# Kernel optimization log

Measured on AMD Instinct MI355X. Metric: run time of the kernel, lower is better.

## Reference

```python
"""Hybrid conditioned decoder trunk: 4 layers, each with a parallel-head-group token mixer
(windowed stick-breaking attention | multi-scale causal pooling | chunked causal spatial-gating MLP)
followed by a dense SwiGLU FFN. Both sub-layers are adaLN-modulated by a per-sequence
conditioning vector c.

Inputs:  x (BATCH, SEQ, D_MODEL) float32, c (BATCH, D_MODEL) float32, stacked per-layer params.
Output:  (BATCH, SEQ, D_MODEL) float32.
"""
import jax, jax.numpy as jnp
from jax import lax
import numpy as np

D_MODEL = 1024
BATCH = 8
SEQ = 8192
DEPTH = 4

HEAD_DIM = 64
SB_WIDTH = D_MODEL // 2
SB_HEADS = SB_WIDTH // HEAD_DIM
Q_BLOCK = 128
SB_WINDOW = 512
KV_SPAN = SB_WINDOW + Q_BLOCK
POOL_WIDTH = D_MODEL // 4
POOL_WINDOWS = (2, 4, 8, 16)
POOL_GROUPS = len(POOL_WINDOWS)
POOL_GROUP_DIM = POOL_WIDTH // POOL_GROUPS
SG_WIDTH = D_MODEL // 4
SG_HEADS = 4
SG_HEAD_DIM = SG_WIDTH // SG_HEADS
CHUNK = 128
MIX_WIDTH = SB_WIDTH + POOL_WIDTH + SG_WIDTH
IN_WIDTH = 3 * SB_WIDTH + POOL_WIDTH + 2 * SG_WIDTH
SPLITS = tuple(int(i) for i in np.cumsum([SB_WIDTH, SB_WIDTH, SB_WIDTH, POOL_WIDTH, SG_WIDTH]))
D_FF = -(-8 * D_MODEL // (3 * 256)) * 256
N_MOD = 6
EPS = 1e-6


def rmsnorm(x, g):
    xf = x.astype(jnp.float32)
    y = xf * lax.rsqrt(jnp.mean(xf * xf, axis=-1, keepdims=True) + EPS)
    return (y * g.astype(jnp.float32)).astype(x.dtype)


def layernorm(x, g):
    xf = x.astype(jnp.float32)
    mu = jnp.mean(xf, axis=-1, keepdims=True)
    var = jnp.mean(jnp.square(xf - mu), axis=-1, keepdims=True)
    return ((xf - mu) * lax.rsqrt(var + EPS) * g.astype(jnp.float32)).astype(x.dtype)


def stick_breaking_attention(q, k, v):
    b, s, h, d = q.shape
    nb = s // Q_BLOCK
    qb = q.reshape(b, nb, Q_BLOCK, h, d).transpose(1, 0, 2, 3, 4)
    pad = ((0, 0), (SB_WINDOW, 0), (0, 0), (0, 0))
    kp = jnp.pad(k.astype(jnp.float32), pad)
    vp = jnp.pad(v.astype(jnp.float32), pad)
    scale = d ** -0.5

    def one_block(args):
        q_blk, i = args
        start = i * Q_BLOCK
        k_blk = lax.dynamic_slice_in_dim(kp, start, KV_SPAN, axis=1)
        v_blk = lax.dynamic_slice_in_dim(vp, start, KV_SPAN, axis=1)
        q_pos = i * Q_BLOCK + jnp.arange(Q_BLOCK)
        key_pos = i * Q_BLOCK - SB_WINDOW + jnp.arange(KV_SPAN)
        valid = ((key_pos[None, :] < q_pos[:, None])
                 & (key_pos[None, :] >= q_pos[:, None] - SB_WINDOW)
                 & (key_pos[None, :] >= 0))
        z = jnp.einsum('bqhd,bkhd->bhqk', q_blk.astype(jnp.float32), k_blk) * scale
        log_rest = jnp.where(valid, jax.nn.log_sigmoid(-z), 0.0)
        later = lax.cumsum(log_rest, axis=3, reverse=True) - log_rest
        w = jnp.where(valid, jnp.exp(log_rest + z + later), 0.0)
        return jnp.einsum('bhqk,bkhd->bqhd', w, v_blk)

    out = lax.map(one_block, (qb, jnp.arange(nb)))
    return out.transpose(1, 0, 2, 3, 4).reshape(b, s, h * d).astype(q.dtype)


def multiscale_pool(p, w_pool, pool_scale):
    b, s, _ = p.shape
    pg = p.astype(jnp.float32).reshape(b, s, POOL_GROUPS, POOL_GROUP_DIM)
    maxw = max(POOL_WINDOWS)
    csp = jnp.pad(jnp.cumsum(pg, axis=1), ((0, 0), (maxw, 0), (0, 0), (0, 0)))
    pos = jnp.arange(s)
    outs = []
    for g, w in enumerate(POOL_WINDOWS):
        window_sum = csp[:, maxw:, g] - csp[:, maxw - w:maxw - w + s, g]
        count = jnp.minimum(pos + 1, w).astype(jnp.float32)[None, :, None]
        outs.append(window_sum / count - pg[:, :, g])
    pooled = jnp.stack(outs, axis=2)
    mixed = jnp.einsum('bsgc,gce->bsge', pooled, w_pool.astype(jnp.float32))
    return (mixed.reshape(b, s, POOL_WIDTH) * pool_scale).astype(p.dtype)


def chunked_spatial_gating(u, vg, sg_norm, w_s, b_s):
    b, s, _ = u.shape
    n = s // CHUNK
    u = jax.nn.gelu(u)
    vn = layernorm(jax.nn.gelu(vg), sg_norm)
    vh = vn.reshape(b, n, CHUNK, SG_HEADS, SG_HEAD_DIM)
    causal = jnp.tril(jnp.ones((CHUNK, CHUNK), dtype=bool))
    ws = jnp.where(causal[None], w_s, 0.0)
    mixed = jnp.einsum('hts,bnshd->bnthd', ws, vh) + b_s.T[None, None, :, :, None]
    return u * mixed.reshape(b, s, SG_WIDTH)


def setup_inputs(seed: int = 0) -> dict:
    key = jax.random.key(seed)
    ks = jax.random.split(key, 20)
    f32 = jnp.float32
    nrm = lambda k, shape, s: jax.random.normal(k, shape, f32) * s
    return {
        'x': nrm(ks[0], (BATCH, SEQ, D_MODEL), 1.0),
        'c': nrm(ks[1], (BATCH, D_MODEL), 1.0),
        'w_ada': nrm(ks[2], (DEPTH, D_MODEL, N_MOD * D_MODEL), 0.5 * D_MODEL ** -0.5),
        'b_ada': nrm(ks[3], (DEPTH, N_MOD * D_MODEL), 0.02),
        'norm_mix_in': 1.0 + nrm(ks[4], (DEPTH, D_MODEL), 0.02),
        'w_in': nrm(ks[5], (DEPTH, D_MODEL, IN_WIDTH), D_MODEL ** -0.5),
        'w_pool': nrm(ks[6], (DEPTH, POOL_GROUPS, POOL_GROUP_DIM, POOL_GROUP_DIM), POOL_GROUP_DIM ** -0.5),
        'pool_scale': 1.0 + nrm(ks[7], (DEPTH, POOL_WIDTH), 0.1),
        'sg_norm': 1.0 + nrm(ks[8], (DEPTH, SG_WIDTH), 0.02),
        'w_s': nrm(ks[9], (DEPTH, SG_HEADS, CHUNK, CHUNK), CHUNK ** -0.5),
        'b_s': 1.0 + nrm(ks[10], (DEPTH, SG_HEADS, CHUNK), 0.02),
        'mix_norm': 1.0 + nrm(ks[11], (DEPTH, MIX_WIDTH), 0.02),
        'w_out': nrm(ks[12], (DEPTH, MIX_WIDTH, D_MODEL), MIX_WIDTH ** -0.5),
        'norm_ffn_in': 1.0 + nrm(ks[13], (DEPTH, D_MODEL), 0.02),
        'w_gate_up': nrm(ks[14], (DEPTH, D_MODEL, 2 * D_FF), D_MODEL ** -0.5),
        'w_down': nrm(ks[15], (DEPTH, D_FF, D_MODEL), D_FF ** -0.5),
        'final_norm': 1.0 + nrm(ks[16], (D_MODEL,), 0.02),
    }


def reference(x, c, w_ada, b_ada, norm_mix_in, w_in, w_pool, pool_scale, sg_norm, w_s, b_s,
              mix_norm, w_out, norm_ffn_in, w_gate_up, w_down, final_norm):
    b, s, _ = x.shape
    c_act = jax.nn.silu(c)
    for l in range(DEPTH):
        mod = (c_act @ w_ada[l] + b_ada[l])[:, None, :]
        sh1, sc1, g1, sh2, sc2, g2 = jnp.split(mod, N_MOD, axis=-1)

        h = rmsnorm(x, norm_mix_in[l]) * (1.0 + sc1) + sh1
        proj = h @ w_in[l]
        q, k, v, p, u, vg = jnp.split(proj, SPLITS, axis=-1)
        a_out = stick_breaking_attention(q.reshape(b, s, SB_HEADS, HEAD_DIM),
                                         k.reshape(b, s, SB_HEADS, HEAD_DIM),
                                         v.reshape(b, s, SB_HEADS, HEAD_DIM))
        p_out = multiscale_pool(p, w_pool[l], pool_scale[l])
        g_out = chunked_spatial_gating(u, vg, sg_norm[l], w_s[l], b_s[l])
        mn = mix_norm[l]
        merged = jnp.concatenate([
            rmsnorm(a_out, mn[:SB_WIDTH]),
            rmsnorm(p_out, mn[SB_WIDTH:SB_WIDTH + POOL_WIDTH]),
            rmsnorm(g_out, mn[SB_WIDTH + POOL_WIDTH:]),
        ], axis=-1)
        x = x + g1 * (merged @ w_out[l])

        h2 = rmsnorm(x, norm_ffn_in[l]) * (1.0 + sc2) + sh2
        gate, up = jnp.split(h2 @ w_gate_up[l], 2, axis=-1)
        x = x + g2 * ((jax.nn.silu(gate) * up) @ w_down[l])
    return rmsnorm(x, final_norm)
```

## Files before the change

### kernel.hip

```cpp
#include <hip/hip_runtime.h>
#include <hip/hip_cooperative_groups.h>
#include <cstdio>
#include <cstdint>
namespace cg = cooperative_groups;
#ifndef MK_MAX_STEP
#define MK_MAX_STEP 100
#define MK_PRO_MASK 7
#endif
#ifndef MK_ONE_LAUNCH
#define MK_ONE_LAUNCH 1
#endif
__device__ __forceinline__ int opaque_tid() { int t = threadIdx.x; asm volatile("" : "+v"(t)); return t; }
__device__ __forceinline__ int opaque_bid() { int b = blockIdx.x; asm volatile("" : "+s"(b)); return b; }
namespace pg8 {
#define PG8_LAS __attribute__((address_space(3)))
typedef unsigned short bf16_t;
typedef short bf16x8 __attribute__((ext_vector_type(8)));
typedef float f32x4 __attribute__((ext_vector_type(4)));
typedef unsigned u32x4 __attribute__((ext_vector_type(4)));
constexpr int BM = 256, BK = 64, HALF = 128, HTB = HALF * BK * 2  , STAGE_BYTES = 8 * HTB, NXCD = 8, WGM = 8;

__host__ __device__ __forceinline__ int lds_byte(int r, int c) { const int st = (r >> 4) * 2 + (c >> 5), rr = r & 15, cc = c & 31, ob = rr * 64 + cc * 2; return st * 1024 + (ob ^ (((ob >> 9) & 1) << 5)); }
__host__ __device__ __forceinline__ void stage_rc(int b, int& R, int& C) { const int st = b / 1024, sb = b % 1024, swz = sb ^ (((sb >> 9) & 1) << 5); R = (st >> 1) * 16 + swz / 64; C = (st & 1) * 32 + (swz % 64) / 2; }
__host__ __device__ __forceinline__ int perm32(int rho) { const int n = rho >> 4, i = rho & 15; return 8 * (i >> 2) + 4 * n + (i & 3); }

struct Unit { int pm, pn; };
struct Gemm { const bf16_t* A; const bf16_t* Bt; int M, N, K; };

struct StaticOrder {
    int nM, nN, nwg, G, c;
    __host__ __device__ void init(int M, int N, int G_, int c_) { nM = M / BM; nN = N / BM; nwg = nM * nN; G = G_; c = c_; }
    __host__ __device__ bool next(int i, Unit& u) const {
        const long L = (long)i * G + c; if (L >= nwg) return false;
        int wgid = (int)L; { const int q = nwg / NXCD, r = nwg % NXCD, xcd = wgid % NXCD, off = wgid / NXCD; wgid = (xcd < r ? xcd * (q + 1) : r * (q + 1) + (xcd - r) * q) + off; }
        const int nig = WGM * nN, gid = wgid / nig, fm = gid * WGM, gsz = (nM - fm) < WGM ? (nM - fm) : WGM;
        u.pm = fm + ((wgid % nig) % gsz); u.pn = (wgid % nig) / gsz; return true;
    }
    __device__ __forceinline__ void a_ready(const Unit&) const {}
    __device__ __forceinline__ void done(const Unit&) const {}
};

typedef float f32x2 __attribute__((ext_vector_type(2)));
typedef __bf16 bf16x2_t __attribute__((ext_vector_type(2)));
__device__ __forceinline__ unsigned cvt_pk_bf16(float lo, float hi) { f32x2 v = {lo, hi}; bf16x2_t b = __builtin_convertvector(v, bf16x2_t); return __builtin_bit_cast(unsigned, b); }
__device__ __forceinline__ float fast_sigmoid(float x) { return __builtin_amdgcn_rcpf(1.0f + __builtin_amdgcn_exp2f(-1.4426950408889634f * x)); }
__device__ __forceinline__ float gelu_tanh(float x) { const float u = 0.7978845608028654f * (x + 0.044715f * x * x * x); return x * fast_sigmoid(2.0f * u); }
__device__ __forceinline__ float silu_f(float x) { return x * fast_sigmoid(x); }

struct EpiProj {
    static constexpr bool PERM = true, AFTER_DRAIN = false;
    bf16_t* O;
    __device__ __forceinline__ void operator()(const f32x4 (&acc)[2][2][4][2], const Unit& u, int wr, int wc, int fr, int fq) const {
        const int row0 = u.pm * BM + wr * 64 + fr, col0 = u.pn * BM + wc * 32 + 8 * fq; const bool act = u.pn >= 7;
#pragma unroll
        for (int ai = 0; ai < 2; ++ai)
#pragma unroll
            for (int m = 0; m < 4; ++m) { bf16_t* rowp = O + (size_t)(row0 + ai * HALF + m * 16) * 2304 + col0;
#pragma unroll
                for (int bj = 0; bj < 2; ++bj) { f32x4 v0 = acc[ai][bj][m][0], v1 = acc[ai][bj][m][1];
                    if (act) { v0 = (f32x4){gelu_tanh(v0[0]), gelu_tanh(v0[1]), gelu_tanh(v0[2]), gelu_tanh(v0[3])}; v1 = (f32x4){gelu_tanh(v1[0]), gelu_tanh(v1[1]), gelu_tanh(v1[2]), gelu_tanh(v1[3])}; }
                    u32x4 w; w.x = cvt_pk_bf16(v0[0], v0[1]); w.y = cvt_pk_bf16(v0[2], v0[3]); w.z = cvt_pk_bf16(v1[0], v1[1]); w.w = cvt_pk_bf16(v1[2], v1[3]);
                    *(u32x4*)(rowp + bj * HALF) = w; } }
    }
};
struct EpiSwiglu {
    static constexpr bool PERM = true, AFTER_DRAIN = false;
    bf16_t* O;
    __device__ __forceinline__ void operator()(const f32x4 (&acc)[2][2][4][2], const Unit& u, int wr, int wc, int fr, int fq) const {
        const int row0 = u.pm * BM + wr * 64 + fr, col0 = u.pn * HALF + wc * 32 + 8 * fq;
#pragma unroll
        for (int ai = 0; ai < 2; ++ai)
#pragma unroll
            for (int m = 0; m < 4; ++m) { bf16_t* rowp = O + (size_t)(row0 + ai * HALF + m * 16) * 2816 + col0;
                const f32x4 g0 = acc[ai][0][m][0], g1 = acc[ai][0][m][1], u0 = acc[ai][1][m][0], u1 = acc[ai][1][m][1];
                u32x4 w; w.x = cvt_pk_bf16(silu_f(g0[0]) * u0[0], silu_f(g0[1]) * u0[1]); w.y = cvt_pk_bf16(silu_f(g0[2]) * u0[2], silu_f(g0[3]) * u0[3]);
                w.z = cvt_pk_bf16(silu_f(g1[0]) * u1[0], silu_f(g1[1]) * u1[1]); w.w = cvt_pk_bf16(silu_f(g1[2]) * u1[2], silu_f(g1[3]) * u1[3]);
                *(u32x4*)rowp = w; }
    }
};
struct EpiRes {
    static constexpr bool PERM = false, AFTER_DRAIN = false;
    const float* xin; float* xout; const float* gate;
    __device__ __forceinline__ void operator()(const f32x4 (&acc)[2][2][4][2], const Unit& u, int wr, int wc, int fr, int fq) const {
        const int col0 = u.pn * BM + wc * 32 + 4 * fq; const float* gp = gate + (size_t)(u.pm >> 5) * 6144 + col0;
        f32x4 gv[2][2];
#pragma unroll
        for (int bj = 0; bj < 2; ++bj)
#pragma unroll
            for (int n = 0; n < 2; ++n) gv[bj][n] = *(const f32x4*)(gp + bj * HALF + n * 16);
#pragma unroll
        for (int ai = 0; ai < 2; ++ai)
#pragma unroll
            for (int m = 0; m < 4; ++m) { const size_t off = (size_t)(u.pm * BM + ai * HALF + wr * 64 + m * 16 + fr) * 1024 + col0;
#pragma unroll
                for (int bj = 0; bj < 2; ++bj)
#pragma unroll
                    for (int n = 0; n < 2; ++n) { const f32x4 xv = *(const f32x4*)(xin + off + bj * HALF + n * 16);
                        *(f32x4*)(xout + off + bj * HALF + n * 16) = xv + gv[bj][n] * acc[ai][bj][m][n]; } }
    }
};
template <class Epi, class Sched, bool ALIGN_EPI = false, bool SP2 = false>
__device__ __forceinline__ void gemm_phase(PG8_LAS unsigned char* lds, const Gemm g, const Sched& S, const Epi& E) {
    const int tid = opaque_tid(), wid = __builtin_amdgcn_readfirstlane(tid >> 6), lane = tid & 63, wr = wid >> 2, wc = wid & 3, fr = lane & 15, fq = lane >> 4;
    const int K = g.K, nt = K / BK;
    unsigned voffA[2], voffB[2];
#pragma unroll
    for (int i = 0; i < 2; ++i) { int R, C; stage_rc(tid * 16 + i * 8192, R, C); const int Rb = Epi::PERM ? ((R & ~31) + perm32(R & 31)) : R;
        voffA[i] = (unsigned)(R * K + C) * 2u; voffB[i] = (unsigned)(Rb * K + C) * 2u; }
    const size_t kstep = (size_t)(BK * 2);
    const size_t hstep = (size_t)HALF * K * 2;
    const size_t tstep = 2 * hstep;
    const unsigned ldsw = (unsigned)wid * 1024u;
    const int aoff = lds_byte(wr * 64 + fr, fq * 8), boff = lds_byte(wc * 32 + fr, fq * 8);
#define PG8_SA(b, h) (((b) * 2 + (h)) * HTB)
#define PG8_SB(b, h) ((4 + (b) * 2 + (h)) * HTB)
#define PG8_STAGE(bufoff, gbase, voff) do { _Pragma("unroll") for (int _i = 0; _i < 2; ++_i) \
        __builtin_amdgcn_global_load_lds((const unsigned*)((const char*)(gbase) + (voff)[_i]), (PG8_LAS unsigned*)(lds + (bufoff) + ldsw + _i * 8192), 16, 0, 0); } while (0)
#define PG8_LDA(dst, b, h) do { _Pragma("unroll") for (int m = 0; m < 4; ++m) _Pragma("unroll") for (int k = 0; k < 2; ++k) dst[m][k] = *(const PG8_LAS bf16x8*)(lds + PG8_SA(b, h) + aoff + m * 2048 + k * 1024); } while (0)
#define PG8_LDB(dst, b, h) do { _Pragma("unroll") for (int n = 0; n < 2; ++n) _Pragma("unroll") for (int k = 0; k < 2; ++k) dst[n][k] = *(const PG8_LAS bf16x8*)(lds + PG8_SB(b, h) + boff + n * 2048 + k * 1024); } while (0)
#define PG8_MMA(ai, bj, At, Bt) do { __builtin_amdgcn_s_setprio(1); _Pragma("unroll") for (int m = 0; m < 4; ++m) _Pragma("unroll") for (int n = 0; n < 2; ++n) _Pragma("unroll") for (int k = 0; k < 2; ++k) \
        acc[ai][bj][m][n] = __builtin_amdgcn_mfma_f32_16x16x32_bf16(Bt[n][k], At[m][k], acc[ai][bj][m][n], 0, 0, 0); __builtin_amdgcn_s_setprio(0); } while (0)
// ... 95 lines not shown
#undef PG8_SCHED
}
}
#define LAS __attribute__((address_space(3)))
typedef unsigned short bf16_t;
typedef short bf16x8 __attribute__((ext_vector_type(8)));
typedef short s16x4 __attribute__((ext_vector_type(4)));
typedef float f32x4 __attribute__((ext_vector_type(4)));
typedef float f32x16 __attribute__((ext_vector_type(16)));
typedef unsigned u32x4 __attribute__((ext_vector_type(4)));
typedef unsigned u32x2 __attribute__((ext_vector_type(2)));
using pg8::cvt_pk_bf16;
constexpr int NB = 8, SEQ = 8192, D = 1024, M = NB * SEQ, INW = 2304, FF = 2816, GU = 2 * FF, DEPTH = 4, NMOD = 6144;
constexpr float EPS = 1e-6f;
constexpr size_t MiB = 1u << 20;
constexpr size_t WS_MOD = 0;
constexpr size_t WS_WSB = 1 * MiB;
constexpr size_t WS_WPB = WS_WSB + 512 * 1024;
constexpr size_t WS_W = 2 * MiB;
constexpr size_t W_IN_OFF = 0, W_OUT_OFF = 5 * MiB, W_GU_OFF = 7 * MiB, W_DN_OFF = 18 * MiB, W_LAYER = 23 * MiB + 512 * 1024;
constexpr size_t WS_H = 96 * MiB;
constexpr size_t WS_P = 224 * MiB;
constexpr size_t WS_END = 576 * MiB;
constexpr size_t WS_BAR = WS_END;
static_assert(WS_W + 4 * W_LAYER <= WS_H && WS_H + (size_t)M * D * 2 <= WS_P && WS_P + (size_t)M * FF * 2 <= WS_END, "ws map");
constexpr int LDS_BYTES = 147456;
constexpr int NTHREADS = 512;

__device__ __forceinline__ void grid_bar(unsigned* ctr, unsigned& target) {
    target += gridDim.x;
    asm volatile("s_waitcnt vmcnt(0)" ::: "memory");
    __syncthreads();
    if (threadIdx.x == 0) {
        __builtin_amdgcn_fence(__ATOMIC_RELEASE, "agent");
        asm volatile("s_waitcnt vmcnt(0)" ::: "memory");
        __hip_atomic_fetch_add(ctr, 1u, __ATOMIC_RELAXED, __HIP_MEMORY_SCOPE_AGENT);
        while (__hip_atomic_load(ctr, __ATOMIC_RELAXED, __HIP_MEMORY_SCOPE_AGENT) < target) __builtin_amdgcn_s_sleep(1);
        __builtin_amdgcn_fence(__ATOMIC_ACQUIRE, "agent");
        asm volatile("s_waitcnt vmcnt(0)" ::: "memory");
    }
    __syncthreads();
}
struct Args { const float* in[17]; float* out; unsigned char* ws; int ph_lo, ph_hi; };

__device__ __forceinline__ float wave_sum(float v) {
#pragma unroll
// ... 51 lines not shown
        else if (r < 2240) { r -= 832; W = a.in[14] + (size_t)l * D * GU; K = D; N = GU; kt = r / 88; nt = r % 88; woff = W_GU_OFF; kind = 1; }
        else { r -= 2240; W = a.in[15] + (size_t)l * FF * D; K = FF; N = D; kt = r / 16; nt = r % 16; woff = W_DN_OFF; }
        bf16_t* WT = (bf16_t*)(a.ws + WS_W + (size_t)l * W_LAYER + woff);
        const int n0 = nt * 64, k0 = kt * 64;
        int dn0 = n0;
        if (kind == 1) { dn0 = n0 < FF ? (n0 / 128) * 256 + (n0 % 128) : ((n0 - FF) / 128) * 256 + 128 + ((n0 - FF) % 128); }
#pragma unroll
        for (int p = 0; p < 2; ++p) { const int row = (tid >> 4) + 32 * p, c4 = tid & 15;
            const f32x4 v = *(const f32x4*)(W + (size_t)(k0 + row) * N + n0 + 4 * c4);
            tile[row * 65 + 4 * c4 + 0] = v[0]; tile[row * 65 + 4 * c4 + 1] = v[1]; tile[row * 65 + 4 * c4 + 2] = v[2]; tile[row * 65 + 4 * c4 + 3] = v[3]; }
        __syncthreads();
        { const int n = tid >> 3, kc = tid & 7; LAS const float* s = tile + (8 * kc) * 65 + n;
          u32x4 o; o.x = cvt_pk_bf16(s[0], s[65]); o.y = cvt_pk_bf16(s[2 * 65], s[3 * 65]); o.z = cvt_pk_bf16(s[4 * 65], s[5 * 65]); o.w = cvt_pk_bf16(s[6 * 65], s[7 * 65]);
          *(u32x4*)(WT + (size_t)(dn0 + n) * K + k0 + 8 * kc) = o; }
        __syncthreads();
    }
    if (MK_PRO_MASK & 4)
    { const float* ws_ = a.in[9]; bf16_t* wsb = (bf16_t*)(a.ws + WS_WSB);
      for (int i = bid * NTHREADS + tid; i < DEPTH * 4 * 128 * 128; i += G * NTHREADS) { const int s = i & 127, t = (i >> 7) & 127; const float v = (s <= t) ? ws_[i] : 0.f; wsb[i] = (bf16_t)(cvt_pk_bf16(v, 0.f) & 0xffffu); }
      const float* wp_ = a.in[6]; bf16_t* wpb = (bf16_t*)(a.ws + WS_WPB);
      for (int i = bid * NTHREADS + tid; i < DEPTH * 4 * 64 * 64; i += G * NTHREADS) { const int c = i & 63, e = (i >> 6) & 63, lg = i >> 12; wpb[i] = (bf16_t)(cvt_pk_bf16(wp_[(lg * 64 + c) * 64 + e], 0.f) & 0xffffu); } }
}

__device__ __forceinline__ void phase_norm(const float* xin, const float* g, const float* sh, const float* sc, bf16_t* hout) {
    const int tid = opaque_tid(), lane = tid & 63, wave = tid >> 6, gw = opaque_bid() * 8 + wave, NGW = gridDim.x * 8;
    const int b = gw & 7, r0 = gw >> 3, rstep = NGW >> 3;
    f32x4 gs[4], sv[4];
#pragma unroll
    for (int j = 0; j < 4; ++j) { const int col = 4 * lane + 256 * j; const f32x4 gg = *(const f32x4*)(g + col), ss = *(const f32x4*)(sc + (size_t)b * NMOD + col);
        gs[j] = gg * (ss + 1.0f); sv[j] = *(const f32x4*)(sh + (size_t)b * NMOD + col); }
    for (int r = r0; r < SEQ; r += rstep) {
        const size_t row = (size_t)b * SEQ + r; const f32x4* xr = (const f32x4*)(xin + row * D) + lane;
        f32x4 v[4]; float s = 0.f;
#pragma unroll
        for (int j = 0; j < 4; ++j) { v[j] = xr[64 * j]; s += (v[j][0] * v[j][0] + v[j][1] * v[j][1]) + (v[j][2] * v[j][2] + v[j][3] * v[j][3]); }
        const float rstd = __builtin_amdgcn_rsqf(wave_sum(s) * (1.0f / D) + EPS);
        u32x2* o = (u32x2*)(hout + row * D) + lane;
#pragma unroll
        for (int j = 0; j < 4; ++j) { const f32x4 y = v[j] * rstd * gs[j] + sv[j]; u32x2 w; w.x = cvt_pk_bf16(y[0], y[1]); w.y = cvt_pk_bf16(y[2], y[3]); o[64 * j] = w; }
    }
}
__device__ __forceinline__ void phase_final(const float* xin, const float* g, float* out) {
    const int tid = opaque_tid(), lane = tid & 63, wave = tid >> 6, gw = opaque_bid() * 8 + wave, NGW = gridDim.x * 8;
    f32x4 gs[4];
#pragma unroll
    for (int j = 0; j < 4; ++j) gs[j] = *(const f32x4*)(g + 4 * lane + 256 * j);
    for (int row = gw; row < M; row += NGW) {
        const f32x4* xr = (const f32x4*)(xin + (size_t)row * D) + lane; f32x4 v[4]; float s = 0.f;
#pragma unroll
        for (int j = 0; j < 4; ++j) { v[j] = xr[64 * j]; s += (v[j][0] * v[j][0] + v[j][1] * v[j][1]) + (v[j][2] * v[j][2] + v[j][3] * v[j][3]); }
        const float rstd = __builtin_amdgcn_rsqf(wave_sum(s) * (1.0f / D) + EPS);
        f32x4* o = (f32x4*)(out + (size_t)row * D) + lane;
#pragma unroll
        for (int j = 0; j < 4; ++j) o[64 * j] = v[j] * rstd * gs[j];
    }
}
__device__ __forceinline__ void attn_unit(int unit, const bf16_t* proj, bf16_t* merged, const float* mn, LAS unsigned char* lds, int wave, int lane) {
    const int b = unit >> 8, q0 = (unit & 255) * 32, n = lane & 31, h = lane >> 5, hd = wave;
    const size_t rowbase = (size_t)b * SEQ;
    constexpr float C1 = 0.125f * 1.4426950408889634f;
    bf16x8 bq[4];
    { const bf16_t* qp = proj + (rowbase + q0 + n) * INW + hd * 64 + 8 * h;
#pragma unroll
      for (int s = 0; s < 4; ++s) bq[s] = *(const bf16x8*)(qp + 16 * s); }
    f32x16 o0, o1;
#pragma unroll
    for (int i = 0; i < 16; ++i) { o0[i] = 0.f; o1[i] = 0.f; }
    float carry = 0.f;
    LAS unsigned char* kl = lds + wave * 9216; LAS unsigned char* vl = kl + 4608;
    const int nkt = min(17, (q0 >> 5) + 1);
    const int q4 = (lane & 15) >> 2, p4 = lane & 3, blk = (lane >> 4) & 1;
    for (int kt = 0; kt < nkt; ++kt) {
        const int k0 = q0 - 32 * kt;
        const bf16_t* kp = proj + (rowbase + k0) * INW + 512 + hd * 64;
        u32x4 kv[4], vv[4];
#pragma unroll
        for (int i = 0; i < 4; ++i) { const int c = lane + 64 * i, row = c >> 3, ch = c & 7; kv[i] = *(const u32x4*)(kp + (size_t)row * INW + ch * 8); vv[i] = *(const u32x4*)(kp + 512 + (size_t)row * INW + ch * 8); }
#pragma unroll
        for (int i = 0; i < 4; ++i) { const int c = lane + 64 * i, row = c >> 3, ch = c & 7; *(LAS u32x4*)(kl + row * 144 + ch * 16) = kv[i]; *(LAS u32x4*)(vl + row * 144 + ch * 16) = vv[i]; }
        asm volatile("s_waitcnt lgkmcnt(0)" ::: "memory");
        f32x16 st;
#pragma unroll
        for (int i = 0; i < 16; ++i) st[i] = 0.f;
#pragma unroll
        for (int s = 0; s < 4; ++s) { const bf16x8 ka = *(LAS const bf16x8*)(kl + n * 144 + (2 * s + h) * 16); st = MFMA32(ka, bq[s], st); }
        float y[16], lr[16], w[16];
#pragma unroll
        for (int i = 0; i < 16; ++i) {
            y[i] = st[i] * C1;
            const float sp = fmaxf(y[i], 0.f) + __builtin_amdgcn_logf(1.0f + __builtin_amdgcn_exp2f(-fabsf(y[i])));
            bool valid = true;
            if (kt == 0) valid = crow(i, h) < n;
            if (kt == 16) valid = crow(i, h) >= n;
            lr[i] = valid ? -sp : 0.f;
        }
        const float G0 = (lr[0] + lr[1]) + (lr[2] + lr[3]), G1 = (lr[4] + lr[5]) + (lr[6] + lr[7]), G2 = (lr[8] + lr[9]) + (lr[10] + lr[11]), G3 = (lr[12] + lr[13]) + (lr[14] + lr[15]);
        const float P0 = __shfl_xor(G0, 32), P1 = __shfl_xor(G1, 32), P2 = __shfl_xor(G2, 32), P3 = __shfl_xor(G3, 32);
        const float S2 = G3 + P3, S1 = S2 + (G2 + P2), S0 = S1 + (G1 + P1), tot = S0 + (G0 + P0);
        float T[4]; T[0] = S0 + (h == 0 ? P0 : 0.f); T[1] = S1 + (h == 0 ? P1 : 0.f); T[2] = S2 + (h == 0 ? P2 : 0.f); T[3] = (h == 0 ? P3 : 0.f);
#pragma unroll
        for (int g = 0; g < 4; ++g) {
            float later = carry + T[g];
#pragma unroll
            for (int j = 3; j >= 0; --j) { const int i = 4 * g + j;
                bool valid = true;
                if (kt == 0) valid = crow(i, h) < n;
                if (kt == 16) valid = crow(i, h) >= n;
                w[i] = valid ? __builtin_amdgcn_exp2f(lr[i] + y[i] + later) : 0.f;
                later += lr[i]; }
        }
        carry += tot;
        const bool done = __builtin_amdgcn_ballot_w64(carry >= -152.0f) == 0ull;
        bf16x8 wf[2];
#pragma unroll
        for (int s = 0; s < 2; ++s) { u32x4 p; p.x = cvt_pk_bf16(w[8 * s], w[8 * s + 1]); p.y = cvt_pk_bf16(w[8 * s + 2], w[8 * s + 3]); p.z = cvt_pk_bf16(w[8 * s + 4], w[8 * s + 5]); p.w = cvt_pk_bf16(w[8 * s + 6], w[8 * s + 7]); wf[s] = __builtin_bit_cast(bf16x8, p); }
#pragma unroll
        for (int s = 0; s < 2; ++s) {
            LAS const unsigned char* vb = vl + (16 * s + 4 * h + q4) * 144 + 32 * blk + 8 * p4;
            const s16x4 lo0 = vtr(vb), hi0 = vtr(vb + 8 * 144), lo1 = vtr(vb + 64), hi1 = vtr(vb + 8 * 144 + 64);
            o0 = MFMA32(cat8(lo0, hi0), wf[s], o0);
            o1 = MFMA32(cat8(lo1, hi1), wf[s], o1);
        }
        asm volatile("" ::: "memory");
        if (done) break;
    }
    float ss = 0.f;
#pragma unroll
    for (int i = 0; i < 16; ++i) ss += o0[i] * o0[i] + o1[i] * o1[i];
    ss += __shfl_xor(ss, 32);
    LAS float* ex = (LAS float*)(lds + 73728);
    if (h == 0) ex[wave * 32 + n] = ss;
    __syncthreads();
    float tot = 0.f;
#pragma unroll
    for (int w8 = 0; w8 < 8; ++w8) tot += ex[w8 * 32 + n];
// ... 119 lines not shown
        for (int gg = 0; gg < 4; ++gg) { const f32x4 ps = *(const f32x4*)(pscale + ebase + 8 * gg);
#pragma unroll
            for (int j = 0; j < 4; ++j) { const float v = acc[tt][4 * gg + j] * ps[j]; acc[tt][4 * gg + j] = v; s += v * v; } }
        s += __shfl_xor(s, 32);
        if (h == 0) ex[wave * 128 + 32 * tt + n] = s; }
    __syncthreads();
#pragma unroll
    for (int tt = 0; tt < 4; ++tt) { const int t = 32 * tt + n; float tot = 0.f;
#pragma unroll
        for (int w8 = 0; w8 < 8; ++w8) tot += ex[w8 * 128 + t];
        const float rstd = __builtin_amdgcn_rsqf(tot * (1.0f / 256.0f) + EPS);
        bf16_t* op = merged + (T0 + t) * D + 512 + ebase; const float* mp = mn + 512 + ebase;
#pragma unroll
        for (int gg = 0; gg < 4; ++gg) { const f32x4 m0 = *(const f32x4*)(mp + 8 * gg); u32x2 a0;
            a0.x = cvt_pk_bf16(acc[tt][4 * gg] * rstd * m0[0], acc[tt][4 * gg + 1] * rstd * m0[1]); a0.y = cvt_pk_bf16(acc[tt][4 * gg + 2] * rstd * m0[2], acc[tt][4 * gg + 3] * rstd * m0[3]);
            *(u32x2*)(op + 8 * gg) = a0; } }
    __syncthreads();
}

__device__ __forceinline__ void phase_mix(const Args& a, int l, LAS unsigned char* lds) {
    const int tid = opaque_tid(), lane = tid & 63, wave = __builtin_amdgcn_readfirstlane(tid >> 6), G = gridDim.x, bid = opaque_bid();
    const bf16_t* proj = (const bf16_t*)(a.ws + WS_P); bf16_t* merged = (bf16_t*)(a.ws + WS_H);
    const float* mn = a.in[11] + (size_t)l * D;
    for (int u = bid; u < M / 32; u += G) attn_unit(u, proj, merged, mn, lds, wave, lane);
    { const float* sgn = a.in[8] + l * 256; const bf16_t* wsb = (const bf16_t*)(a.ws + WS_WSB) + (size_t)l * 4 * 128 * 128; const float* bs = a.in[10] + l * 4 * 128;
      for (int u = bid; u < M / 128; u += G) sg_unit(u, proj, merged, mn, sgn, wsb, bs, lds, tid, wave, lane); }
    { const bf16_t* wpb = (const bf16_t*)(a.ws + WS_WPB) + (size_t)l * 4 * 64 * 64; const float* pscale = a.in[7] + l * 256;
      for (int u = bid; u < M / 128; u += G) pool_unit(u, proj, merged, mn, wpb, pscale, lds, tid, wave, lane); }
}
constexpr int N_STEPS = 2 + 7 * DEPTH;
__global__ void __launch_bounds__(NTHREADS, 2) fwd(Args args) {
    extern __shared__ __attribute__((aligned(16))) unsigned char lds_raw[];
    LAS unsigned char* lds = (LAS unsigned char*)lds_raw;
#if MK_ONE_LAUNCH
#define SEAM() grid_bar(bar_ctr, bar_target)
#define SEAM_CG() do { __syncthreads(); cg::this_grid().sync(); } while (0)
#else
#define SEAM() do { } while (0)
#define SEAM_CG() do { } while (0)
#endif
#define RUN(k) (args.ph_lo <= (k) && (k) < args.ph_hi && (k) < MK_MAX_STEP)
    unsigned char* ws = args.ws;
    const float* mod = (const float*)(ws + WS_MOD);
    bf16_t* hbuf = (bf16_t*)(ws + WS_H); bf16_t* pbuf = (bf16_t*)(ws + WS_P);
    unsigned* bar_ctr = (unsigned*)(ws + WS_BAR); unsigned bar_target = 0u; (void)bar_ctr; (void)bar_target;
    if (RUN(0)) phase_pro(args, lds);
    SEAM_CG();
#pragma nounroll
    for (int l = 0; l < DEPTH; ++l) {
        const int s0 = 1 + 7 * l;
        const float* xin = (l == 0) ? args.in[0] : args.out;
        const float* modl = mod + (size_t)l * 8 * NMOD;
        const unsigned char* wl = ws + WS_W + (size_t)l * W_LAYER;
        if (RUN(s0 + 0)) phase_norm(xin, args.in[4] + l * D, modl, modl + 1024, hbuf);
        SEAM();
        if (RUN(s0 + 1)) { pg8::Gemm g{hbuf, (const bf16_t*)(wl + W_IN_OFF), M, INW, D}; pg8::StaticOrder S; S.init(M, INW, gridDim.x, opaque_bid()); pg8::EpiProj E{pbuf};
            pg8::gemm_phase<pg8::EpiProj, pg8::StaticOrder, true, true>(lds, g, S, E); }
        SEAM();
        if (RUN(s0 + 2)) phase_mix(args, l, lds);
        SEAM();
        if (RUN(s0 + 3)) { pg8::Gemm g{hbuf, (const bf16_t*)(wl + W_OUT_OFF), M, D, D}; pg8::StaticOrder S; S.init(M, D, gridDim.x, opaque_bid()); pg8::EpiRes E{xin, args.out, modl + 2048};
            pg8::gemm_phase<pg8::EpiRes, pg8::StaticOrder, true, true>(lds, g, S, E); }
        SEAM();
        if (RUN(s0 + 4)) phase_norm(args.out, args.in[13] + l * D, modl + 3072, modl + 4096, hbuf);
        SEAM();
        if (RUN(s0 + 5)) { pg8::Gemm g{hbuf, (const bf16_t*)(wl + W_GU_OFF), M, GU, D}; pg8::StaticOrder S; S.init(M, GU, gridDim.x, opaque_bid()); pg8::EpiSwiglu E{pbuf};
            pg8::gemm_phase<pg8::EpiSwiglu, pg8::StaticOrder, true, true>(lds, g, S, E); }
        SEAM();
        if (RUN(s0 + 6)) { pg8::Gemm g{pbuf, (const bf16_t*)(wl + W_DN_OFF), M, D, FF}; pg8::StaticOrder S; S.init(M, D, gridDim.x, opaque_bid()); pg8::EpiRes E{args.out, args.out, modl + 5120};
            pg8::gemm_phase<pg8::EpiRes, pg8::StaticOrder, true, true>(lds, g, S, E); }
        SEAM();
    }
    if (RUN(N_STEPS - 1)) phase_final(args.out, args.in[16], args.out);
#undef RUN
#undef SEAM
#undef SEAM_CG
}

extern "C" void kernel_launch(void* const* d_in, const int* in_sizes, int n_in, void* d_out, int out_size, void* d_ws, size_t ws_size, hipStream_t stream) {
    static int grid = 0;
    if (grid == 0) {
        if (n_in != 17 || in_sizes[0] != M * D || out_size != M * D || ws_size < WS_END + 256) { fprintf(stderr, "kernel_launch: unexpected shapes (n_in %d in0 %d out %d ws %zu)\n", n_in, n_in > 0 ? in_sizes[0] : -1, out_size, ws_size); grid = -1; return; }
        int dev = 0, cus = 0, per_cu = 0;
        if (hipGetDevice(&dev) != hipSuccess || hipDeviceGetAttribute(&cus, hipDeviceAttributeMultiprocessorCount, dev) != hipSuccess) { grid = -1; return; }
        if (hipFuncSetAttribute((const void*)fwd, hipFuncAttributeMaxDynamicSharedMemorySize, LDS_BYTES) != hipSuccess) { fprintf(stderr, "kernel_launch: hipFuncSetAttribute failed\n"); grid = -1; return; }
        if (hipOccupancyMaxActiveBlocksPerMultiprocessor(&per_cu, (const void*)fwd, NTHREADS, LDS_BYTES) != hipSuccess || per_cu < 1) { fprintf(stderr, "kernel_launch: occupancy query gave %d\n", per_cu); per_cu = 1; }
        (void)hipGetLastError();
        grid = cus * per_cu;
    }
    if (grid < 0) return;
    Args a{};
    for (int i = 0; i < 17; ++i) a.in[i] = (const float*)d_in[i];
    a.out = (float*)d_out; a.ws = (unsigned char*)d_ws;
#if MK_ONE_LAUNCH
    if (hipMemsetAsync((char*)d_ws + WS_BAR, 0, 256, stream) != hipSuccess) { fprintf(stderr, "kernel_launch: memset failed\n"); return; }
    a.ph_lo = 0; a.ph_hi = N_STEPS;
    void* params[] = {&a};
    hipError_t e = hipLaunchCooperativeKernel((const void*)fwd, dim3(grid), dim3(NTHREADS), params, LDS_BYTES, stream);
    if (e != hipSuccess) fprintf(stderr, "cooperative launch failed: %s (grid %d)\n", hipGetErrorString(e), grid);
#else
    for (int k = 0; k < N_STEPS && k < (MK_MAX_STEP > 0 ? MK_MAX_STEP : 1); ++k) { a.ph_lo = k; a.ph_hi = k + 1; hipLaunchKernelGGL(fwd, dim3(grid), dim3(NTHREADS), LDS_BYTES, stream, a); }
#endif
}
```

Measured before the change: 8.493 ms.

## Fuse adaLN rmsnorm into GEMM epilogues, rewrite stick-breaking in product form

The standalone per-layer norm phases and their grid barriers are removed. The residual GEMM epilogue now writes a bf16 x*gain*(1+scale) tensor and atomically accumulates per-row sums of squares. The following GEMM applies the rsqrt row scale, plus a precomputed shift@W bias, in its epilogue. Separately, the stick-breaking attention moves from log-space to a multiplicative sigmoid formulation, prefetches the next K/V tile into registers, and switches attention units to contiguous per-block ranges. The risks are extra atomics, more workspace, and bf16 rounding of unnormalized activations.

```diff
diff --git a/kernel.hip b/kernel.hip
--- a/kernel.hip
+++ b/kernel.hip
@@ -40,6 +40,7 @@
     __device__ __forceinline__ void done(const Unit&) const {}
 };
 
+typedef unsigned u32x2 __attribute__((ext_vector_type(2)));
 typedef float f32x2 __attribute__((ext_vector_type(2)));
 typedef __bf16 bf16x2_t __attribute__((ext_vector_type(2)));
 __device__ __forceinline__ unsigned cvt_pk_bf16(float lo, float hi) { f32x2 v = {lo, hi}; bf16x2_t b = __builtin_convertvector(v, bf16x2_t); return __builtin_bit_cast(unsigned, b); }
@@ -49,15 +50,26 @@
 
 struct EpiProj {
     static constexpr bool PERM = true, AFTER_DRAIN = false;
-    bf16_t* O;
+    bf16_t* O; const float* rowsq; const float* shw;
     __device__ __forceinline__ void operator()(const f32x4 (&acc)[2][2][4][2], const Unit& u, int wr, int wc, int fr, int fq) const {
         const int row0 = u.pm * BM + wr * 64 + fr, col0 = u.pn * BM + wc * 32 + 8 * fq; const bool act = u.pn >= 7;
+        f32x4 bv[2][2];
+#pragma unroll
+        for (int bj = 0; bj < 2; ++bj)
+#pragma unroll
+            for (int n = 0; n < 2; ++n) bv[bj][n] = rowsq ? *(const f32x4*)(shw + (size_t)(u.pm >> 5) * 2304 + col0 + bj * HALF + 4 * n) : (f32x4){0.f, 0.f, 0.f, 0.f};
+        float rsv[2][4];
 #pragma unroll
         for (int ai = 0; ai < 2; ++ai)
 #pragma unroll
+            for (int m = 0; m < 4; ++m) rsv[ai][m] = rowsq ? rowsq[row0 + ai * HALF + m * 16] : 0.f;
+#pragma unroll
+        for (int ai = 0; ai < 2; ++ai)
+#pragma unroll
             for (int m = 0; m < 4; ++m) { bf16_t* rowp = O + (size_t)(row0 + ai * HALF + m * 16) * 2304 + col0;
-#pragma unroll
-                for (int bj = 0; bj < 2; ++bj) { f32x4 v0 = acc[ai][bj][m][0], v1 = acc[ai][bj][m][1];
+                const float rs = rowsq ? __builtin_amdgcn_rsqf(rsv[ai][m] * (1.0f / 1024.0f) + 1e-6f) : 1.0f;
+#pragma unroll
+                for (int bj = 0; bj < 2; ++bj) { f32x4 v0 = acc[ai][bj][m][0] * rs + bv[bj][0], v1 = acc[ai][bj][m][1] * rs + bv[bj][1];
                     if (act) { v0 = (f32x4){gelu_tanh(v0[0]), gelu_tanh(v0[1]), gelu_tanh(v0[2]), gelu_tanh(v0[3])}; v1 = (f32x4){gelu_tanh(v1[0]), gelu_tanh(v1[1]), gelu_tanh(v1[2]), gelu_tanh(v1[3])}; }
                     u32x4 w; w.x = cvt_pk_bf16(v0[0], v0[1]); w.y = cvt_pk_bf16(v0[2], v0[3]); w.z = cvt_pk_bf16(v1[0], v1[1]); w.w = cvt_pk_bf16(v1[2], v1[3]);
                     *(u32x4*)(rowp + bj * HALF) = w; } }
@@ -65,14 +77,22 @@
 };
 struct EpiSwiglu {
     static constexpr bool PERM = true, AFTER_DRAIN = false;
-    bf16_t* O;
+    bf16_t* O; const float* rowsq; const float* shw;
     __device__ __forceinline__ void operator()(const f32x4 (&acc)[2][2][4][2], const Unit& u, int wr, int wc, int fr, int fq) const {
         const int row0 = u.pm * BM + wr * 64 + fr, col0 = u.pn * HALF + wc * 32 + 8 * fq;
+        const float* sp = shw + (size_t)(u.pm >> 5) * 5632 + u.pn * BM + wc * 32 + 8 * fq;
+        const f32x4 bg0 = *(const f32x4*)(sp), bg1 = *(const f32x4*)(sp + 4), bu0 = *(const f32x4*)(sp + HALF), bu1 = *(const f32x4*)(sp + HALF + 4);
+        float rsv[2][4];
 #pragma unroll
         for (int ai = 0; ai < 2; ++ai)
 #pragma unroll
+            for (int m = 0; m < 4; ++m) rsv[ai][m] = rowsq[row0 + ai * HALF + m * 16];
+#pragma unroll
+        for (int ai = 0; ai < 2; ++ai)
+#pragma unroll
             for (int m = 0; m < 4; ++m) { bf16_t* rowp = O + (size_t)(row0 + ai * HALF + m * 16) * 2816 + col0;
-                const f32x4 g0 = acc[ai][0][m][0], g1 = acc[ai][0][m][1], u0 = acc[ai][1][m][0], u1 = acc[ai][1][m][1];
+                const float rs = __builtin_amdgcn_rsqf(rsv[ai][m] * (1.0f / 1024.0f) + 1e-6f);
+                const f32x4 g0 = acc[ai][0][m][0] * rs + bg0, g1 = acc[ai][0][m][1] * rs + bg1, u0 = acc[ai][1][m][0] * rs + bu0, u1 = acc[ai][1][m][1] * rs + bu1;
                 u32x4 w; w.x = cvt_pk_bf16(silu_f(g0[0]) * u0[0], silu_f(g0[1]) * u0[1]); w.y = cvt_pk_bf16(silu_f(g0[2]) * u0[2], silu_f(g0[3]) * u0[3]);
                 w.z = cvt_pk_bf16(silu_f(g1[0]) * u1[0], silu_f(g1[1]) * u1[1]); w.w = cvt_pk_bf16(silu_f(g1[2]) * u1[2], silu_f(g1[3]) * u1[3]);
                 *(u32x4*)rowp = w; }
@@ -81,22 +101,35 @@
 struct EpiRes {
     static constexpr bool PERM = false, AFTER_DRAIN = false;
     const float* xin; float* xout; const float* gate;
+    bf16_t* xs; float* rowsq; const float* gn; const float* scn;
     __device__ __forceinline__ void operator()(const f32x4 (&acc)[2][2][4][2], const Unit& u, int wr, int wc, int fr, int fq) const {
         const int col0 = u.pn * BM + wc * 32 + 4 * fq; const float* gp = gate + (size_t)(u.pm >> 5) * 6144 + col0;
-        f32x4 gv[2][2];
+        f32x4 gv[2][2], gs[2][2];
 #pragma unroll
         for (int bj = 0; bj < 2; ++bj)
 #pragma unroll
-            for (int n = 0; n < 2; ++n) gv[bj][n] = *(const f32x4*)(gp + bj * HALF + n * 16);
-#pragma unroll
-        for (int ai = 0; ai < 2; ++ai)
-#pragma unroll
-            for (int m = 0; m < 4; ++m) { const size_t off = (size_t)(u.pm * BM + ai * HALF + wr * 64 + m * 16 + fr) * 1024 + col0;
+            for (int n = 0; n < 2; ++n) { gv[bj][n] = *(const f32x4*)(gp + bj * HALF + n * 16);
+                gs[bj][n] = xs ? *(const f32x4*)(gn + col0 + bj * HALF + n * 16) * (*(const f32x4*)(scn + (size_t)(u.pm >> 5) * 6144 + col0 + bj * HALF + n * 16) + 1.0f) : (f32x4){0.f, 0.f, 0.f, 0.f}; }
+        const size_t base = (size_t)(u.pm * BM + wr * 64 + fr) * 1024 + col0;
+        f32x4 xb[3][4];
+#define EPIRES_LOAD(G) do { _Pragma("unroll") for (int bj_ = 0; bj_ < 2; ++bj_) _Pragma("unroll") for (int n_ = 0; n_ < 2; ++n_) \
+            xb[(G) % 3][bj_ * 2 + n_] = *(const f32x4*)(xin + base + (size_t)(((G) >> 2) * HALF + ((G) & 3) * 16) * 1024 + bj_ * HALF + n_ * 16); } while (0)
+        EPIRES_LOAD(0); EPIRES_LOAD(1);
+#pragma unroll
+        for (int g = 0; g < 8; ++g) { const int ai = g >> 2, m = g & 3;
+            if (g + 2 < 8) EPIRES_LOAD(g + 2);
+            { const int row = u.pm * BM + ai * HALF + wr * 64 + m * 16 + fr; const size_t off = (size_t)row * 1024 + col0; float ssq = 0.f;
 #pragma unroll
                 for (int bj = 0; bj < 2; ++bj)
 #pragma unroll
-                    for (int n = 0; n < 2; ++n) { const f32x4 xv = *(const f32x4*)(xin + off + bj * HALF + n * 16);
-                        *(f32x4*)(xout + off + bj * HALF + n * 16) = xv + gv[bj][n] * acc[ai][bj][m][n]; } }
+                    for (int n = 0; n < 2; ++n) { const f32x4 xv = xb[g % 3][bj * 2 + n];
+                        const f32x4 o = xv + gv[bj][n] * acc[ai][bj][m][n];
+                        *(f32x4*)(xout + off + bj * HALF + n * 16) = o;
+                        if (xs) { ssq += (o[0] * o[0] + o[1] * o[1]) + (o[2] * o[2] + o[3] * o[3]); const f32x4 y = o * gs[bj][n];
+                            u32x2 w; w.x = cvt_pk_bf16(y[0], y[1]); w.y = cvt_pk_bf16(y[2], y[3]); *(u32x2*)(xs + off + bj * HALF + n * 16) = w; } }
+                if (xs) { ssq += __shfl_xor(ssq, 16); ssq += __shfl_xor(ssq, 32);
+                    if (fq == 0) __hip_atomic_fetch_add(rowsq + row, ssq, __ATOMIC_RELAXED, __HIP_MEMORY_SCOPE_AGENT); } } }
+#undef EPIRES_LOAD
     }
 };
 template <class Epi, class Sched, bool ALIGN_EPI = false, bool SP2 = false>
@@ -238,6 +271,11 @@
 constexpr size_t WS_H = 96 * MiB;
 constexpr size_t WS_P = 224 * MiB;
 constexpr size_t WS_END = 576 * MiB;
+constexpr size_t WS_SHW1 = 577 * MiB;
+constexpr size_t WS_SHW2 = 578 * MiB;
+constexpr size_t WS_RSQA = 579 * MiB, WS_RSQB = 579 * MiB + 512 * 1024;
+constexpr size_t WS_XS2 = 580 * MiB;
+constexpr size_t WS_END2 = 708 * MiB;
 constexpr size_t WS_BAR = WS_END;
 static_assert(WS_W + 4 * W_LAYER <= WS_H && WS_H + (size_t)M * D * 2 <= WS_P && WS_P + (size_t)M * FF * 2 <= WS_END, "ws map");
 constexpr int LDS_BYTES = 147456;
@@ -335,6 +373,33 @@
       for (int i = bid * NTHREADS + tid; i < DEPTH * 4 * 64 * 64; i += G * NTHREADS) { const int c = i & 63, e = (i >> 6) & 63, lg = i >> 12; wpb[i] = (bf16_t)(cvt_pk_bf16(wp_[(lg * 64 + c) * 64 + e], 0.f) & 0xffffu); } }
 }
 
+__device__ __forceinline__ void phase_pro2(const Args& a) {
+    const int tid = opaque_tid(), lane = tid & 63, wave = tid >> 6, gw = opaque_bid() * 8 + wave, NGW = gridDim.x * 8;
+    const int pair = gw & 7, l = pair >> 1, which = pair & 1, N = which ? GU : INW;
+    const float* sh = (const float*)(a.ws + WS_MOD) + (size_t)l * 8 * NMOD + (which ? 3072 : 0);
+    const bf16_t* WT = (const bf16_t*)(a.ws + WS_W + (size_t)l * W_LAYER + (which ? W_GU_OFF : W_IN_OFF));
+    float* out = (float*)(a.ws + (which ? WS_SHW2 : WS_SHW1)) + (size_t)l * 8 * N;
+    f32x4 sv[8][4];
+#pragma unroll
+    for (int b = 0; b < 8; ++b)
+#pragma unroll
+        for (int j = 0; j < 4; ++j) sv[b][j] = *(const f32x4*)(sh + (size_t)b * NMOD + 16 * lane + 4 * j);
+    for (int n = gw >> 3; n < N; n += NGW >> 3) {
+        const u32x4 w0 = *(const u32x4*)(WT + (size_t)n * D + 16 * lane), w1 = *(const u32x4*)(WT + (size_t)n * D + 16 * lane + 8);
+        const f32x4 f0 = {bflo(w0.x), bfhi(w0.x), bflo(w0.y), bfhi(w0.y)}, f1 = {bflo(w0.z), bfhi(w0.z), bflo(w0.w), bfhi(w0.w)};
+        const f32x4 f2 = {bflo(w1.x), bfhi(w1.x), bflo(w1.y), bfhi(w1.y)}, f3 = {bflo(w1.z), bfhi(w1.z), bflo(w1.w), bfhi(w1.w)};
+        float r[8];
+#pragma unroll
+        for (int b = 0; b < 8; ++b) { const f32x4 p = sv[b][0] * f0 + sv[b][1] * f1 + sv[b][2] * f2 + sv[b][3] * f3; r[b] = wave_sum((p[0] + p[1]) + (p[2] + p[3])); }
+        if (lane == 0) {
+#pragma unroll
+            for (int b = 0; b < 8; ++b) out[(size_t)b * N + n] = r[b]; }
+    }
+}
+__device__ __forceinline__ void zero_rows(float* p) {
+    for (int i = opaque_bid() * NTHREADS + opaque_tid(); i < M; i += gridDim.x * NTHREADS) p[i] = 0.f;
+}
+
 __device__ __forceinline__ void phase_norm(const float* xin, const float* g, const float* sh, const float* sc, bf16_t* hout) {
     const int tid = opaque_tid(), lane = tid & 63, wave = tid >> 6, gw = opaque_bid() * 8 + wave, NGW = gridDim.x * 8;
     const int b = gw & 7, r0 = gw >> 3, rstep = NGW >> 3;
@@ -379,51 +444,49 @@
     f32x16 o0, o1;
 #pragma unroll
     for (int i = 0; i < 16; ++i) { o0[i] = 0.f; o1[i] = 0.f; }
-    float carry = 0.f;
+    float carry = 1.f;
     LAS unsigned char* kl = lds + wave * 9216; LAS unsigned char* vl = kl + 4608;
     const int nkt = min(17, (q0 >> 5) + 1);
     const int q4 = (lane & 15) >> 2, p4 = lane & 3, blk = (lane >> 4) & 1;
+    u32x4 kv[4], vv[4];
+    const bf16_t* kp = proj + (rowbase + q0) * INW + 512 + hd * 64 + (size_t)(lane >> 3) * INW + (lane & 7) * 8;
+#pragma unroll
+    for (int i = 0; i < 4; ++i) { kv[i] = *(const u32x4*)(kp + (size_t)(8 * i) * INW); vv[i] = *(const u32x4*)(kp + 512 + (size_t)(8 * i) * INW); }
     for (int kt = 0; kt < nkt; ++kt) {
-        const int k0 = q0 - 32 * kt;
-        const bf16_t* kp = proj + (rowbase + k0) * INW + 512 + hd * 64;
-        u32x4 kv[4], vv[4];
-#pragma unroll
-        for (int i = 0; i < 4; ++i) { const int c = lane + 64 * i, row = c >> 3, ch = c & 7; kv[i] = *(const u32x4*)(kp + (size_t)row * INW + ch * 8); vv[i] = *(const u32x4*)(kp + 512 + (size_t)row * INW + ch * 8); }
 #pragma unroll
         for (int i = 0; i < 4; ++i) { const int c = lane + 64 * i, row = c >> 3, ch = c & 7; *(LAS u32x4*)(kl + row * 144 + ch * 16) = kv[i]; *(LAS u32x4*)(vl + row * 144 + ch * 16) = vv[i]; }
+        if (kt + 1 < nkt) { kp -= (size_t)32 * INW;
+#pragma unroll
+            for (int i = 0; i < 4; ++i) { kv[i] = *(const u32x4*)(kp + (size_t)(8 * i) * INW); vv[i] = *(const u32x4*)(kp + 512 + (size_t)(8 * i) * INW); } }
         asm volatile("s_waitcnt lgkmcnt(0)" ::: "memory");
         f32x16 st;
 #pragma unroll
         for (int i = 0; i < 16; ++i) st[i] = 0.f;
 #pragma unroll
         for (int s = 0; s < 4; ++s) { const bf16x8 ka = *(LAS const bf16x8*)(kl + n * 144 + (2 * s + h) * 16); st = MFMA32(ka, bq[s], st); }
-        float y[16], lr[16], w[16];
+        float be[16], om[16], w[16];
 #pragma unroll
         for (int i = 0; i < 16; ++i) {
-            y[i] = st[i] * C1;
-            const float sp = fmaxf(y[i], 0.f) + __builtin_amdgcn_logf(1.0f + __builtin_amdgcn_exp2f(-fabsf(y[i])));
-            bool valid = true;
-            if (kt == 0) valid = crow(i, h) < n;
-            if (kt == 16) valid = crow(i, h) >= n;
-            lr[i] = valid ? -sp : 0.f;
+            const float e = __builtin_amdgcn_exp2f(fminf(st[i] * (-C1), 80.f));
+            be[i] = __builtin_amdgcn_rcpf(1.0f + e);
+            om[i] = e * be[i];
         }
-        const float G0 = (lr[0] + lr[1]) + (lr[2] + lr[3]), G1 = (lr[4] + lr[5]) + (lr[6] + lr[7]), G2 = (lr[8] + lr[9]) + (lr[10] + lr[11]), G3 = (lr[12] + lr[13]) + (lr[14] + lr[15]);
+        if (kt == 0 || kt == 16) {
+#pragma unroll
+            for (int i = 0; i < 16; ++i) { const bool valid = (kt == 0) ? (crow(i, h) < n) : (crow(i, h) >= n); be[i] = valid ? be[i] : 0.f; om[i] = valid ? om[i] : 1.f; }
+        }
+        const float G0 = (om[0] * om[1]) * (om[2] * om[3]), G1 = (om[4] * om[5]) * (om[6] * om[7]), G2 = (om[8] * om[9]) * (om[10] * om[11]), G3 = (om[12] * om[13]) * (om[14] * om[15]);
         const float P0 = __shfl_xor(G0, 32), P1 = __shfl_xor(G1, 32), P2 = __shfl_xor(G2, 32), P3 = __shfl_xor(G3, 32);
-        const float S2 = G3 + P3, S1 = S2 + (G2 + P2), S0 = S1 + (G1 + P1), tot = S0 + (G0 + P0);
-        float T[4]; T[0] = S0 + (h == 0 ? P0 : 0.f); T[1] = S1 + (h == 0 ? P1 : 0.f); T[2] = S2 + (h == 0 ? P2 : 0.f); T[3] = (h == 0 ? P3 : 0.f);
+        const float S2 = G3 * P3, S1 = S2 * (G2 * P2), S0 = S1 * (G1 * P1), tot = S0 * (G0 * P0);
+        float T[4]; T[0] = S0 * (h == 0 ? P0 : 1.f); T[1] = S1 * (h == 0 ? P1 : 1.f); T[2] = S2 * (h == 0 ? P2 : 1.f); T[3] = (h == 0 ? P3 : 1.f);
 #pragma unroll
         for (int g = 0; g < 4; ++g) {
-            float later = carry + T[g];
-#pragma unroll
-            for (int j = 3; j >= 0; --j) { const int i = 4 * g + j;
-                bool valid = true;
-                if (kt == 0) valid = crow(i, h) < n;
-                if (kt == 16) valid = crow(i, h) >= n;
-                w[i] = valid ? __builtin_amdgcn_exp2f(lr[i] + y[i] + later) : 0.f;
-                later += lr[i]; }
+            float later = carry * T[g];
+#pragma unroll
+            for (int j = 3; j >= 0; --j) { const int i = 4 * g + j; w[i] = be[i] * later; later *= om[i]; }
         }
-        carry += tot;
-        const bool done = __builtin_amdgcn_ballot_w64(carry >= -152.0f) == 0ull;
+        carry *= tot;
+        const bool done = __builtin_amdgcn_ballot_w64(carry >= 1e-37f) == 0ull;
         bf16x8 wf[2];
 #pragma unroll
         for (int s = 0; s < 2; ++s) { u32x4 p; p.x = cvt_pk_bf16(w[8 * s], w[8 * s + 1]); p.y = cvt_pk_bf16(w[8 * s + 2], w[8 * s + 3]); p.z = cvt_pk_bf16(w[8 * s + 4], w[8 * s + 5]); p.w = cvt_pk_bf16(w[8 * s + 6], w[8 * s + 7]); wf[s] = __builtin_bit_cast(bf16x8, p); }
@@ -589,13 +652,14 @@
     const int tid = opaque_tid(), lane = tid & 63, wave = __builtin_amdgcn_readfirstlane(tid >> 6), G = gridDim.x, bid = opaque_bid();
     const bf16_t* proj = (const bf16_t*)(a.ws + WS_P); bf16_t* merged = (bf16_t*)(a.ws + WS_H);
     const float* mn = a.in[11] + (size_t)l * D;
-    for (int u = bid; u < M / 32; u += G) attn_unit(u, proj, merged, mn, lds, wave, lane);
+    { const int per = (M / 32 + G - 1) / G;
+      for (int u = bid * per; u < min(M / 32, (bid + 1) * per); ++u) attn_unit(u, proj, merged, mn, lds, wave, lane); }
     { const float* sgn = a.in[8] + l * 256; const bf16_t* wsb = (const bf16_t*)(a.ws + WS_WSB) + (size_t)l * 4 * 128 * 128; const float* bs = a.in[10] + l * 4 * 128;
       for (int u = bid; u < M / 128; u += G) sg_unit(u, proj, merged, mn, sgn, wsb, bs, lds, tid, wave, lane); }
     { const bf16_t* wpb = (const bf16_t*)(a.ws + WS_WPB) + (size_t)l * 4 * 64 * 64; const float* pscale = a.in[7] + l * 256;
       for (int u = bid; u < M / 128; u += G) pool_unit(u, proj, merged, mn, wpb, pscale, lds, tid, wave, lane); }
 }
-constexpr int N_STEPS = 2 + 7 * DEPTH;
+constexpr int N_STEPS = 3 + 5 * DEPTH;
 __global__ void __launch_bounds__(NTHREADS, 2) fwd(Args args) {
     extern __shared__ __attribute__((aligned(16))) unsigned char lds_raw[];
     LAS unsigned char* lds = (LAS unsigned char*)lds_raw;
@@ -613,28 +677,34 @@
     unsigned* bar_ctr = (unsigned*)(ws + WS_BAR); unsigned bar_target = 0u; (void)bar_ctr; (void)bar_target;
     if (RUN(0)) phase_pro(args, lds);
     SEAM_CG();
+    bf16_t* xs2 = (bf16_t*)(ws + WS_XS2); float* rsqA = (float*)(ws + WS_RSQA); float* rsqB = (float*)(ws + WS_RSQB);
+    if (RUN(1)) { phase_pro2(args); phase_norm(args.in[0], args.in[4], mod, mod + 1024, hbuf); }
+    SEAM();
 #pragma nounroll
     for (int l = 0; l < DEPTH; ++l) {
-        const int s0 = 1 + 7 * l;
+        const int s0 = 2 + 5 * l;
         const float* xin = (l == 0) ? args.in[0] : args.out;
         const float* modl = mod + (size_t)l * 8 * NMOD;
         const unsigned char* wl = ws + WS_W + (size_t)l * W_LAYER;
-        if (RUN(s0 + 0)) phase_norm(xin, args.in[4] + l * D, modl, modl + 1024, hbuf);
-        SEAM();
-        if (RUN(s0 + 1)) { pg8::Gemm g{hbuf, (const bf16_t*)(wl + W_IN_OFF), M, INW, D}; pg8::StaticOrder S; S.init(M, INW, gridDim.x, opaque_bid()); pg8::EpiProj E{pbuf};
+        if (RUN(s0 + 0)) { zero_rows(rsqA);
+            pg8::Gemm g{hbuf, (const bf16_t*)(wl + W_IN_OFF), M, INW, D}; pg8::StaticOrder S; S.init(M, INW, gridDim.x, opaque_bid());
+            pg8::EpiProj E{pbuf, l == 0 ? nullptr : rsqB, (const float*)(ws + WS_SHW1) + (size_t)l * 8 * INW};
             pg8::gemm_phase<pg8::EpiProj, pg8::StaticOrder, true, true>(lds, g, S, E); }
         SEAM();
-        if (RUN(s0 + 2)) phase_mix(args, l, lds);
+        if (RUN(s0 + 1)) phase_mix(args, l, lds);
         SEAM();
-        if (RUN(s0 + 3)) { pg8::Gemm g{hbuf, (const bf16_t*)(wl + W_OUT_OFF), M, D, D}; pg8::StaticOrder S; S.init(M, D, gridDim.x, opaque_bid()); pg8::EpiRes E{xin, args.out, modl + 2048};
+        if (RUN(s0 + 2)) { pg8::Gemm g{hbuf, (const bf16_t*)(wl + W_OUT_OFF), M, D, D}; pg8::StaticOrder S; S.init(M, D, gridDim.x, opaque_bid());
+            pg8::EpiRes E{xin, args.out, modl + 2048, xs2, rsqA, args.in[13] + l * D, modl + 4096};
             pg8::gemm_phase<pg8::EpiRes, pg8::StaticOrder, true, true>(lds, g, S, E); }
         SEAM();
-        if (RUN(s0 + 4)) phase_norm(args.out, args.in[13] + l * D, modl + 3072, modl + 4096, hbuf);
-        SEAM();
-        if (RUN(s0 + 5)) { pg8::Gemm g{hbuf, (const bf16_t*)(wl + W_GU_OFF), M, GU, D}; pg8::StaticOrder S; S.init(M, GU, gridDim.x, opaque_bid()); pg8::EpiSwiglu E{pbuf};
+        if (RUN(s0 + 3)) { zero_rows(rsqB);
+            pg8::Gemm g{xs2, (const bf16_t*)(wl + W_GU_OFF), M, GU, D}; pg8::StaticOrder S; S.init(M, GU, gridDim.x, opaque_bid());
+            pg8::EpiSwiglu E{pbuf, rsqA, (const float*)(ws + WS_SHW2) + (size_t)l * 8 * GU};
             pg8::gemm_phase<pg8::EpiSwiglu, pg8::StaticOrder, true, true>(lds, g, S, E); }
         SEAM();
-        if (RUN(s0 + 6)) { pg8::Gemm g{pbuf, (const bf16_t*)(wl + W_DN_OFF), M, D, FF}; pg8::StaticOrder S; S.init(M, D, gridDim.x, opaque_bid()); pg8::EpiRes E{args.out, args.out, modl + 5120};
+        if (RUN(s0 + 4)) { const bool last = (l == DEPTH - 1); const int ln = last ? l : l + 1;
+            pg8::Gemm g{pbuf, (const bf16_t*)(wl + W_DN_OFF), M, D, FF}; pg8::StaticOrder S; S.init(M, D, gridDim.x, opaque_bid());
+            pg8::EpiRes E{args.out, args.out, modl + 5120, last ? nullptr : hbuf, rsqB, args.in[4] + ln * D, mod + (size_t)ln * 8 * NMOD + 1024};
             pg8::gemm_phase<pg8::EpiRes, pg8::StaticOrder, true, true>(lds, g, S, E); }
         SEAM();
     }
@@ -647,7 +717,7 @@
 extern "C" void kernel_launch(void* const* d_in, const int* in_sizes, int n_in, void* d_out, int out_size, void* d_ws, size_t ws_size, hipStream_t stream) {
     static int grid = 0;
     if (grid == 0) {
-        if (n_in != 17 || in_sizes[0] != M * D || out_size != M * D || ws_size < WS_END + 256) { fprintf(stderr, "kernel_launch: unexpected shapes (n_in %d in0 %d out %d ws %zu)\n", n_in, n_in > 0 ? in_sizes[0] : -1, out_size, ws_size); grid = -1; return; }
+        if (n_in != 17 || in_sizes[0] != M * D || out_size != M * D || ws_size < WS_END2) { fprintf(stderr, "kernel_launch: unexpected shapes (n_in %d in0 %d out %d ws %zu)\n", n_in, n_in > 0 ? in_sizes[0] : -1, out_size, ws_size); grid = -1; return; }
         int dev = 0, cus = 0, per_cu = 0;
         if (hipGetDevice(&dev) != hipSuccess || hipDeviceGetAttribute(&cus, hipDeviceAttributeMultiprocessorCount, dev) != hipSuccess) { grid = -1; return; }
         if (hipFuncSetAttribute((const void*)fwd, hipFuncAttributeMaxDynamicSharedMemorySize, LDS_BYTES) != hipSuccess) { fprintf(stderr, "kernel_launch: hipFuncSetAttribute failed\n"); grid = -1; return; }
```

Measured after the change: 8.216 ms. 1.03x faster.
